# Optimization experiments

Hardware: AMD Instinct MI355X
Metric: run time of the kernel (lower is better)

## Reference

```python
"""Hybrid bidirectional encoder trunk: DEPTH interleaved layers (even layers use multi-head latent attention, odd layers use windowed GQA with ALiBi and sink logits). Every layer also cross-attends into 256 memory tokens and applies a SiLU gate path before one output projection.

Inputs:
  x_prompt (BATCH, SEQ, D_MODEL), x_sample (DEC_BATCH, DEC_SEQ, D_MODEL)
  mem_prompt (BATCH, 256, D_MODEL), mem_sample (DEC_BATCH, 256, D_MODEL)
  weights shared by both request groups.
Outputs: (y_prompt (BATCH, SEQ, D_MODEL), y_sample (DEC_BATCH, DEC_SEQ, D_MODEL)).
"""
import jax, jax.numpy as jnp
from jax import lax

D_MODEL = 1024
BATCH = 8
SEQ = 4096
DEPTH = 2
DEC_BATCH = 4
DEC_SEQ = 4096

N_MEM = 256
MEM_HEADS = 4
MEM_HEAD_DIM = 128
MEM_WIDTH = MEM_HEADS * MEM_HEAD_DIM

MLA_HEADS = 8
MLA_Q_RANK = 384
MLA_KV_RANK = 256
MLA_NOPE = 128
MLA_ROPE = 64
MLA_V = 128
MLA_QK = MLA_NOPE + MLA_ROPE
ROPE_THETA = 10000.0

SWA_HEADS = 16
SWA_KV_HEADS = 2
SWA_HEAD_DIM = 64
SWA_GROUP = SWA_HEADS // SWA_KV_HEADS
WINDOW = 128
BLOCK = 128

MIX_WIDTH = 1024
BRANCH_WIDTH = MIX_WIDTH + MEM_WIDTH
EPS = 1e-6
NEG = -1e30

N_A = (DEPTH + 1) // 2
N_B = DEPTH // 2

IN_A = MLA_Q_RANK + MLA_KV_RANK + MLA_ROPE + MEM_WIDTH + BRANCH_WIDTH
SPLIT_A = (MLA_Q_RANK, MLA_Q_RANK + MLA_KV_RANK, MLA_Q_RANK + MLA_KV_RANK + MLA_ROPE,
           MLA_Q_RANK + MLA_KV_RANK + MLA_ROPE + MEM_WIDTH)
SWA_Q_W = SWA_HEADS * SWA_HEAD_DIM
SWA_KV_W = SWA_KV_HEADS * SWA_HEAD_DIM
IN_B = SWA_Q_W + 2 * SWA_KV_W + MEM_WIDTH + BRANCH_WIDTH
SPLIT_B = (SWA_Q_W, SWA_Q_W + SWA_KV_W, SWA_Q_W + 2 * SWA_KV_W, SWA_Q_W + 2 * SWA_KV_W + MEM_WIDTH)


def rmsnorm(x, g):
    x32 = x.astype(jnp.float32)
    y = x32 * lax.rsqrt(jnp.mean(x32 * x32, axis=-1, keepdims=True) + EPS)
    return (y * g.astype(jnp.float32)).astype(x.dtype)


def rope_tables(seq):
    inv = 1.0 / (ROPE_THETA ** (jnp.arange(0, MLA_ROPE, 2, dtype=jnp.float32) / MLA_ROPE))
    ang = jnp.arange(seq, dtype=jnp.float32)[:, None] * inv[None, :]
    return jnp.cos(ang), jnp.sin(ang)


def apply_rope(x, cos, sin):
    half = x.shape[-1] // 2
    x1, x2 = x[..., :half], x[..., half:]
    c = cos.astype(x.dtype)
    s = sin.astype(x.dtype)
    return jnp.concatenate([x1 * c - x2 * s, x2 * c + x1 * s], axis=-1)


def alibi_slopes(n):
    return 2.0 ** (-8.0 * jnp.arange(1, n + 1, dtype=jnp.float32) / n)


def mla_mixer(c_q, c_kv, k_r, q_a_norm, w_q_b, kv_a_norm, w_kv_b, q_norm, k_norm):
    B, S, _ = c_q.shape
    q = (rmsnorm(c_q, q_a_norm) @ w_q_b).reshape(B, S, MLA_HEADS, MLA_QK)
    kv = (rmsnorm(c_kv, kv_a_norm) @ w_kv_b).reshape(B, S, MLA_HEADS, MLA_NOPE + MLA_V)
    k_nope, v = kv[..., :MLA_NOPE], kv[..., MLA_NOPE:]
    k = jnp.concatenate([k_nope, jnp.broadcast_to(k_r[:, :, None, :], (B, S, MLA_HEADS, MLA_ROPE))], axis=-1)
    q = rmsnorm(q, q_norm)
    k = rmsnorm(k, k_norm)
    cos, sin = rope_tables(S)
    cos, sin = cos[None, :, None, :], sin[None, :, None, :]
    q = jnp.concatenate([q[..., :MLA_NOPE], apply_rope(q[..., MLA_NOPE:], cos, sin)], axis=-1)
    k = jnp.concatenate([k[..., :MLA_NOPE], apply_rope(k[..., MLA_NOPE:], cos, sin)], axis=-1)
    nq = S // BLOCK
    qb = q.reshape(B, nq, BLOCK, MLA_HEADS, MLA_QK).transpose(1, 0, 2, 3, 4)
    scale = MLA_QK ** -0.5

    def attend(q_blk):
        s = jnp.einsum('bqhd,bkhd->bhqk', q_blk, k).astype(jnp.float32) * scale
        p = jax.nn.softmax(s, axis=-1).astype(v.dtype)
        return jnp.einsum('bhqk,bkhd->bqhd', p, v)

    o = lax.map(attend, qb)
    return o.transpose(1, 0, 2, 3, 4).reshape(B, S, MLA_HEADS * MLA_V)


def swa_mixer(q, k, v, q_norm, k_norm, sink):
    B, S, _ = q.shape
    q = rmsnorm(q.reshape(B, S, SWA_HEADS, SWA_HEAD_DIM), q_norm)
    k = rmsnorm(k.reshape(B, S, SWA_KV_HEADS, SWA_HEAD_DIM), k_norm)
    v = v.reshape(B, S, SWA_KV_HEADS, SWA_HEAD_DIM)
    nq = S // BLOCK
    pad = ((0, 0), (BLOCK, BLOCK), (0, 0), (0, 0))
    kp = jnp.pad(k, pad)
    vp = jnp.pad(v, pad)
    qb = q.reshape(B, nq, BLOCK, SWA_KV_HEADS, SWA_GROUP, SWA_HEAD_DIM).transpose(1, 0, 2, 3, 4, 5)
    slopes = alibi_slopes(SWA_HEADS).reshape(SWA_KV_HEADS, SWA_GROUP)[None, :, :, None, None]
    sink_l = sink.astype(jnp.float32).reshape(SWA_KV_HEADS, SWA_GROUP)[None, :, :, None, None]
    rel = jnp.arange(3 * BLOCK)[None, :] - BLOCK - jnp.arange(BLOCK)[:, None]
    dist = jnp.abs(rel).astype(jnp.float32)
    in_window = jnp.abs(rel) <= WINDOW
    scale = SWA_HEAD_DIM ** -0.5

    def attend(args):
        i, q_blk = args
        start = i * BLOCK
        k_blk = lax.dynamic_slice_in_dim(kp, start, 3 * BLOCK, axis=1)
        v_blk = lax.dynamic_slice_in_dim(vp, start, 3 * BLOCK, axis=1)
        key_pos = start - BLOCK + jnp.arange(3 * BLOCK)
        valid = in_window & ((key_pos >= 0) & (key_pos < S))[None, :]
        s = jnp.einsum('bqkgd,bjkd->bkgqj', q_blk, k_blk).astype(jnp.float32) * scale
        s = jnp.where(valid, s - slopes * dist, NEG)
        sk = jnp.broadcast_to(sink_l, s.shape[:-1] + (1,))
        p = jax.nn.softmax(jnp.concatenate([s, sk], axis=-1), axis=-1)[..., :-1]
        return jnp.einsum('bkgqj,bjkd->bqkgd', p.astype(v_blk.dtype), v_blk)

    o = lax.map(attend, (jnp.arange(nq), qb))
    return o.transpose(1, 0, 2, 3, 4, 5).reshape(B, S, SWA_Q_W)


def memory_attention(q, mem, mem_norm, w_mem_kv, q_norm, k_norm):
    B, S, _ = q.shape
    q = rmsnorm(q.reshape(B, S, MEM_HEADS, MEM_HEAD_DIM), q_norm)
    kv = rmsnorm(mem, mem_norm) @ w_mem_kv
    k = rmsnorm(kv[..., :MEM_WIDTH].reshape(B, N_MEM, MEM_HEADS, MEM_HEAD_DIM), k_norm)
    v = kv[..., MEM_WIDTH:].reshape(B, N_MEM, MEM_HEADS, MEM_HEAD_DIM)
    s = jnp.einsum('bshd,bnhd->bhsn', q, k).astype(jnp.float32) * (MEM_HEAD_DIM ** -0.5)
    p = jax.nn.softmax(s, axis=-1).astype(v.dtype)
    return jnp.einsum('bhsn,bnhd->bshd', p, v).reshape(B, S, MEM_WIDTH)


def trunk(x, mem, p):
    for i in range(DEPTH):
        h = rmsnorm(x, p['norm_in'][i])
        j = i // 2
        if i % 2 == 0:
            z = h @ p['a_w_in'][j]
            c_q, c_kv, k_r, q_mem, gate = jnp.split(z, SPLIT_A, axis=-1)
            mix = mla_mixer(c_q, c_kv, k_r, p['a_q_a_norm'][j], p['a_w_q_b'][j],
                            p['a_kv_a_norm'][j], p['a_w_kv_b'][j], p['a_q_norm'][j], p['a_k_norm'][j])
        else:
            z = h @ p['b_w_in'][j]
            q, k, v, q_mem, gate = jnp.split(z, SPLIT_B, axis=-1)
            mix = swa_mixer(q, k, v, p['b_q_norm'][j], p['b_k_norm'][j], p['b_sink'][j])
        mem_o = memory_attention(q_mem, mem, p['mem_norm'][i], p['w_mem_kv'][i],
                                 p['mem_q_norm'][i], p['mem_k_norm'][i])
        branch = jnp.concatenate([mix, mem_o], axis=-1) * jax.nn.silu(gate)
        x = x + branch @ p['w_out'][i]
    return x


def setup_inputs(seed: int = 0) -> dict:
    key = jax.random.key(seed)
    ks = jax.random.split(key, 24)
    f32 = jnp.float32

    def nrm(k, shape, scale):
        return jax.random.normal(k, shape, f32) * scale

    def gain(k, shape):
        return 1.0 + 0.02 * jax.random.normal(k, shape, f32)

    return {
        'x_prompt': nrm(ks[0], (BATCH, SEQ, D_MODEL), 1.0),
        'x_sample': nrm(ks[1], (DEC_BATCH, DEC_SEQ, D_MODEL), 1.0),
        'mem_prompt': nrm(ks[2], (BATCH, N_MEM, D_MODEL), 1.0),
        'mem_sample': nrm(ks[3], (DEC_BATCH, N_MEM, D_MODEL), 1.0),
        'norm_in': gain(ks[4], (DEPTH, D_MODEL)),
        'w_out': nrm(ks[5], (DEPTH, BRANCH_WIDTH, D_MODEL), BRANCH_WIDTH ** -0.5),
        'mem_norm': gain(ks[6], (DEPTH, D_MODEL)),
        'w_mem_kv': nrm(ks[7], (DEPTH, D_MODEL, 2 * MEM_WIDTH), D_MODEL ** -0.5),
        'mem_q_norm': gain(ks[8], (DEPTH, MEM_HEAD_DIM)),
        'mem_k_norm': gain(ks[9], (DEPTH, MEM_HEAD_DIM)),
        'a_w_in': nrm(ks[10], (N_A, D_MODEL, IN_A), D_MODEL ** -0.5),
        'a_q_a_norm': gain(ks[11], (N_A, MLA_Q_RANK)),
        'a_w_q_b': nrm(ks[12], (N_A, MLA_Q_RANK, MLA_HEADS * MLA_QK), MLA_Q_RANK ** -0.5),
        'a_kv_a_norm': gain(ks[13], (N_A, MLA_KV_RANK)),
        'a_w_kv_b': nrm(ks[14], (N_A, MLA_KV_RANK, MLA_HEADS * (MLA_NOPE + MLA_V)), MLA_KV_RANK ** -0.5),
        'a_q_norm': gain(ks[15], (N_A, MLA_QK)),
        'a_k_norm': gain(ks[16], (N_A, MLA_QK)),
        'b_w_in': nrm(ks[17], (N_B, D_MODEL, IN_B), D_MODEL ** -0.5),
        'b_q_norm': gain(ks[18], (N_B, SWA_HEAD_DIM)),
        'b_k_norm': gain(ks[19], (N_B, SWA_HEAD_DIM)),
        'b_sink': nrm(ks[20], (N_B, SWA_HEADS), 0.5),
    }


def reference(x_prompt, x_sample, mem_prompt, mem_sample, norm_in, w_out, mem_norm, w_mem_kv,
              mem_q_norm, mem_k_norm, a_w_in, a_q_a_norm, a_w_q_b, a_kv_a_norm, a_w_kv_b,
              a_q_norm, a_k_norm, b_w_in, b_q_norm, b_k_norm, b_sink):
    p = {
        'norm_in': norm_in, 'w_out': w_out, 'mem_norm': mem_norm, 'w_mem_kv': w_mem_kv,
        'mem_q_norm': mem_q_norm, 'mem_k_norm': mem_k_norm,
        'a_w_in': a_w_in, 'a_q_a_norm': a_q_a_norm, 'a_w_q_b': a_w_q_b, 'a_kv_a_norm': a_kv_a_norm,
        'a_w_kv_b': a_w_kv_b, 'a_q_norm': a_q_norm, 'a_k_norm': a_k_norm,
        'b_w_in': b_w_in, 'b_q_norm': b_q_norm, 'b_k_norm': b_k_norm, 'b_sink': b_sink,
    }
    y_prompt = trunk(x_prompt, mem_prompt, p)
    y_sample = trunk(x_sample, mem_sample, p)
    return (y_prompt, y_sample)
```

## Files before the change

### kernel.hip

```cpp
#include <hip/hip_runtime.h>
#include <hip/hip_bf16.h>
#include <hip/hip_cooperative_groups.h>
#include <cstdio>
#include <cstdint>
namespace cg = cooperative_groups;

#ifndef MK_COOP
#define MK_COOP 1
#endif

using bf16   = __hip_bfloat16;
using bf16x8 = __attribute__((ext_vector_type(8))) short;
using s16x4  = __attribute__((ext_vector_type(4))) short;
using f32x16 = __attribute__((ext_vector_type(16))) float;
using f32x4  = __attribute__((ext_vector_type(4))) float;
using u32x4  = __attribute__((ext_vector_type(4))) unsigned;
using u32x2  = __attribute__((ext_vector_type(2))) unsigned;
using bf2_t  = __attribute__((ext_vector_type(2))) __bf16;
#define DEVI __device__ __forceinline__
typedef const __attribute__((address_space(4))) float* cfloat_p;
#define SBAR() __builtin_amdgcn_sched_barrier(0)
#define LAUNDER_TID(tid) int tid = threadIdx.x; asm volatile("" : "+v"(tid))
#define LAUNDER_PTR(ptr) asm volatile("" : "+s"(ptr))

constexpr int NTOK = 49152, SEQ = 4096, NPROMPT_TOK = 32768;
constexpr int NMEMROW = 3072, NPROMPT_MEM = 2048;
constexpr float EPS = 1e-6f;
constexpr float LOG2E = 1.4426950408889634f;

constexpr size_t MiB = 1ull << 20;
constexpr size_t WA_BYTES = 2816ull * 1024 * 2, WB_BYTES = 3328ull * 1024 * 2, WO_BYTES = 1024ull * 1536 * 2, WM_BYTES = 1024ull * 1024 * 2;
constexpr size_t WQ_BYTES = 1536ull * 384 * 2, WKV_BYTES = 2048ull * 256 * 2, MEMKV_BYTES = 3072ull * 1024 * 2;
constexpr size_t OFF_WA = 0;
constexpr size_t OFF_WB = OFF_WA + WA_BYTES;
constexpr size_t OFF_WO = OFF_WB + WB_BYTES;
constexpr size_t OFF_WM = OFF_WO + 2 * WO_BYTES;
constexpr size_t OFF_WQ = OFF_WM + 2 * WM_BYTES;
constexpr size_t OFF_WKV = OFF_WQ + WQ_BYTES;
constexpr size_t OFF_MEMKV = OFF_WKV + WKV_BYTES;
constexpr size_t OFF_MEMB = OFF_MEMKV + 2 * MEMKV_BYTES;
constexpr size_t OFF_SS0 = OFF_MEMB + 3072ull * 1024 * 2;
constexpr size_t OFF_SS1 = OFF_SS0 + NTOK * 4ull;
constexpr size_t OFF_SSM = OFF_SS1 + NTOK * 4ull;
constexpr size_t OFF_ROPE = OFF_SSM + NMEMROW * 4ull;
constexpr size_t OFF_W_END = OFF_ROPE + 2ull * 4096 * 32 * 4;
constexpr size_t OFF_BAR = 60 * MiB - 4096;
static_assert(OFF_W_END <= OFF_BAR, "weight region overflow");
constexpr size_t OFF_XB = 60 * MiB, OFF_Q0 = 60 * MiB, OFF_K0 = 204 * MiB, OFF_V0 = 348 * MiB, OFF_ZA = 446 * MiB, OFF_MEMO0 = 446 * MiB;
constexpr size_t OFF_X1B = 204 * MiB, OFF_Z1A = 60 * MiB, OFF_KN = 180 * MiB, OFF_MEMO1 = 204 * MiB, OFF_Z1B = 300 * MiB;
constexpr size_t WS_NEED = 512 * MiB;

struct Params {
  const float *x_prompt, *x_sample, *mem_prompt, *mem_sample, *norm_in, *w_out, *mem_norm, *w_mem_kv, *mem_q_norm, *mem_k_norm;
  const float *a_w_in, *a_q_a_norm, *a_w_q_b, *a_kv_a_norm, *a_w_kv_b, *a_q_norm, *a_k_norm, *b_w_in, *b_q_norm, *b_k_norm, *b_sink;
  float* out; char* ws;
};

extern __shared__ __attribute__((aligned(16))) char g_smem[];
constexpr int LDS_BYTES = 131072;

DEVI int crow(int r, int hi) { return (r & 3) + 8 * (r >> 2) + 4 * hi; }
DEVI unsigned cvtpk(float lo, float hi) { unsigned r; asm volatile("v_cvt_pk_bf16_f32 %0, %1, %2" : "=v"(r) : "v"(lo), "v"(hi)); return r; }
DEVI float bflo(unsigned w) { return __uint_as_float(w << 16); }
DEVI float bfhi(unsigned w) { return __uint_as_float(w & 0xffff0000u); }
DEVI float swap_sum(float v) { auto rr = __builtin_amdgcn_permlane32_swap(__float_as_uint(v), __float_as_uint(v), false, false); return __uint_as_float(rr[0]) + __uint_as_float(rr[1]); }
DEVI float swap_max(float v) { auto rr = __builtin_amdgcn_permlane32_swap(__float_as_uint(v), __float_as_uint(v), false, false); return fmaxf(__uint_as_float(rr[0]), __uint_as_float(rr[1])); }
#define PK4(P, BASE, OUT) do { unsigned a0_ = cvtpk(P[BASE + 0], P[BASE + 1]), a1_ = cvtpk(P[BASE + 2], P[BASE + 3]);   \
    unsigned b0_ = cvtpk(P[BASE + 4], P[BASE + 5]), b1_ = cvtpk(P[BASE + 6], P[BASE + 7]);                              \
    auto r0_ = __builtin_amdgcn_permlane32_swap(a0_, b0_, false, false); auto r1_ = __builtin_amdgcn_permlane32_swap(a1_, b1_, false, false); \
    u32x4 w_ = {r0_[0], r1_[0], r0_[1], r1_[1]}; OUT = __builtin_bit_cast(bf16x8, w_); } while (0)
DEVI const float* x_row(const Params& p, int tok) { return tok < NPROMPT_TOK ? p.x_prompt + (size_t)tok * 1024 : p.x_sample + (size_t)(tok - NPROMPT_TOK) * 1024; }
DEVI const float* mem_row(const Params& p, int r) { return r < NPROMPT_MEM ? p.mem_prompt + (size_t)r * 1024 : p.mem_sample + (size_t)(r - NPROMPT_MEM) * 1024; }
DEVI int remap_tile(int it) {
  const int G = gridDim.x, b = blockIdx.x;
  return (G & 7) ? it * G + b : it * G + (b & 7) * (G >> 3) + (b >> 3);
}

DEVI void wt_job(const float* __restrict__ W, const float* __restrict__ g, bf16* __restrict__ out, int K, int N, int Npad, long gt, long gsz) {
  const int nq = Npad >> 2; const long total = (long)nq * (K >> 3);
  for (long i = gt; i < total; i += gsz) {
    const int n4 = (int)(i % nq) << 2; const int k0 = (int)(i / nq) << 3;
    f32x4 v[8];
    if (n4 < N) {
#pragma unroll
      for (int j = 0; j < 8; ++j) { v[j] = *reinterpret_cast<const f32x4*>(W + (size_t)(k0 + j) * N + n4); const float gj = g ? g[k0 + j] : 1.f; v[j][0] *= gj; v[j][1] *= gj; v[j][2] *= gj; v[j][3] *= gj; }
    } else {
#pragma unroll
      for (int j = 0; j < 8; ++j) v[j] = f32x4{0.f, 0.f, 0.f, 0.f};
    }
#pragma unroll
    for (int c = 0; c < 4; ++c)
      *reinterpret_cast<u32x4*>(out + (size_t)(n4 + c) * K + k0) = u32x4{cvtpk(v[0][c], v[1][c]), cvtpk(v[2][c], v[3][c]), cvtpk(v[4][c], v[5][c]), cvtpk(v[6][c], v[7][c])};
  }
}
DEVI void row_job4(const Params& p, int r0, int lane) {
  char* ws = p.ws;
  f32x4 v[4][4];
#pragma unroll
  for (int k = 0; k < 4; ++k) { const int r = r0 + k;
    const float* src = r < NTOK ? x_row(p, r) : mem_row(p, r - NTOK);
#pragma unroll
    for (int i = 0; i < 2; ++i) { v[k][2 * i] = *reinterpret_cast<const f32x4*>(src + lane * 8 + 512 * i); v[k][2 * i + 1] = *reinterpret_cast<const f32x4*>(src + lane * 8 + 512 * i + 4); } }
#pragma unroll
  for (int k = 0; k < 4; ++k) { const int r = r0 + k;
    bf16* dst = r < NTOK ? (bf16*)(ws + OFF_XB) + (size_t)r * 1024 : (bf16*)(ws + OFF_MEMB) + (size_t)(r - NTOK) * 1024;
    float ss = 0.f;
#pragma unroll
    for (int i = 0; i < 2; ++i) { const f32x4 a = v[k][2 * i], c = v[k][2 * i + 1];
      ss += a[0] * a[0] + a[1] * a[1] + a[2] * a[2] + a[3] * a[3] + c[0] * c[0] + c[1] * c[1] + c[2] * c[2] + c[3] * c[3];
      *reinterpret_cast<u32x4*>(dst + lane * 8 + 512 * i) = u32x4{cvtpk(a[0], a[1]), cvtpk(a[2], a[3]), cvtpk(c[0], c[1]), cvtpk(c[2], c[3])}; }
#pragma unroll
    for (int o = 32; o > 0; o >>= 1) ss += __shfl_xor(ss, o, 64);
    if (lane == 0) { if (r < NTOK) ((float*)(ws + OFF_SS0))[r] = ss; else ((float*)(ws + OFF_SSM))[r - NTOK] = ss; }
  }
}
DEVI void phase_prep(const Params& p) {
  char* ws = p.ws; LAUNDER_TID(tid);
  const long gt = (long)blockIdx.x * 512 + tid, gsz = (long)gridDim.x * 512;
  wt_job(p.a_w_in, p.norm_in, (bf16*)(ws + OFF_WA), 1024, 2752, 2816, gt, gsz);
  wt_job(p.b_w_in, p.norm_in + 1024, (bf16*)(ws + OFF_WB), 1024, 3328, 3328, gt, gsz);
  wt_job(p.w_out, nullptr, (bf16*)(ws + OFF_WO), 1536, 1024, 1024, gt, gsz);
  wt_job(p.w_out + 1536 * 1024, nullptr, (bf16*)(ws + OFF_WO + WO_BYTES), 1536, 1024, 1024, gt, gsz);
  wt_job(p.w_mem_kv, p.mem_norm, (bf16*)(ws + OFF_WM), 1024, 1024, 1024, gt, gsz);
  wt_job(p.w_mem_kv + 1024 * 1024, p.mem_norm + 1024, (bf16*)(ws + OFF_WM + WM_BYTES), 1024, 1024, 1024, gt, gsz);
  wt_job(p.a_w_q_b, p.a_q_a_norm, (bf16*)(ws + OFF_WQ), 384, 1536, 1536, gt, gsz);
  wt_job(p.a_w_kv_b, p.a_kv_a_norm, (bf16*)(ws + OFF_WKV), 256, 2048, 2048, gt, gsz);
  float* rc = (float*)(ws + OFF_ROPE); float* rs = rc + 4096 * 32;
  for (long i = gt; i < 4096 * 32; i += gsz) {
    const int pos = (int)(i >> 5), f = (int)(i & 31);
    const float inv = exp2f(-(float)f * (13.287712379549449f / 32.f));
    float rev = (float)pos * inv * 0.15915494309189535f; rev -= floorf(rev);
    rc[i] = __builtin_amdgcn_cosf(rev); rs[i] = __builtin_amdgcn_sinf(rev);
  }
  float* ss1 = (float*)(ws + OFF_SS1);
  for (long i = gt; i < NTOK; i += gsz) ss1[i] = 0.f;
  const int wid = tid >> 6, lane = tid & 63;
  const int nw = gridDim.x * 8;
  for (int r = (blockIdx.x * 8 + wid) * 4; r < NTOK + NMEMROW; r += nw * 4) row_job4(p, r, lane);
}

enum { G_Z0 = 0, G_MKV0 = 1, G_MKV1 = 2, G_OUT0 = 3, G_Z1 = 4, G_OUT1 = 5 };
constexpr int BK = 64, HALF = 128, HT = HALF * BK;
DEVI int lds_byte(int r, int c) { int st = (r >> 4) * 2 + (c >> 5), rr = r & 15, cc = c & 31, ob = rr * 64 + cc * 2; return st * 1024 + (ob ^ (((ob >> 9) & 1) << 5)); }
DEVI void stage_rc(int b, int& R, int& C) { int st = b / 1024, sb = b % 1024, swz = sb ^ (((sb >> 9) & 1) << 5); R = (st >> 1) * 16 + swz / 64; C = (st & 1) * 32 + (swz % 64) / 2; }

template <int MODE> DEVI const bf16* a_ptr(const Params& p, int kt, int& lda) {
  char* ws = p.ws; const int k = kt * 64;
  if constexpr (MODE == G_Z0) { lda = 1024; return (const bf16*)(ws + OFF_XB) + k; }
  else if constexpr (MODE == G_MKV0 || MODE == G_MKV1) { lda = 1024; return (const bf16*)(ws + OFF_MEMB) + k; }
  else if constexpr (MODE == G_Z1) { lda = 1024; return (const bf16*)(ws + OFF_X1B) + k; }
  else if constexpr (MODE == G_OUT0) {
    if (k < 1024) { lda = 1536; return (const bf16*)(ws + OFF_Q0) + (k >> 7) * 192 + (k & 127); }
    lda = 512; return (const bf16*)(ws + OFF_MEMO0) + (k - 1024);
  } else {
    if (k < 1024) { lda = 1280; return (const bf16*)(ws + OFF_Z1A) + k; }
    lda = 512; return (const bf16*)(ws + OFF_MEMO1) + (k - 1024);
  }
}

template <int MODE>
DEVI void gemm_tile(const Params& p, int pm, int pn) {
  constexpr int K = (MODE == G_OUT0 || MODE == G_OUT1) ? 1536 : 1024;
  constexpr int nt = K / BK;
  char* ws = p.ws; LAUNDER_TID(tid);
  const bf16* Bt = (const bf16*)(ws + (MODE == G_Z0 ? OFF_WA : MODE == G_MKV0 ? OFF_WM : MODE == G_MKV1 ? OFF_WM + WM_BYTES : MODE == G_OUT0 ? OFF_WO : MODE == G_Z1 ? OFF_WB : OFF_WO + WO_BYTES));
  bf16* shm = (bf16*)g_smem;
  const int brow = pm * 256, bcol = pn * 256;
#define SA(b, h) (shm + ((b) * 2 + (h)) * HT)
#define SB(b, h) (shm + (4 + (b) * 2 + (h)) * HT)
#define STAGE_B(P, half, kt) do { const bf16* _g = Bt + (size_t)(bcol + (half) * HALF) * K + (size_t)(kt) * BK;              \
    _Pragma("unroll") for (int _i = 0; _i < 2; ++_i)                                                                          \
      __builtin_amdgcn_global_load_lds((const unsigned*)(_g + ((st_rc[_i] & 255) * K + (st_rc[_i] >> 8))), (unsigned*)((char*)(P) + tid * 16 + _i * 8192), 16, 0, 0); } while (0)
#define STAGE_A(P, half, kt) do { int _lda; const bf16* _g = a_ptr<MODE>(p, (kt), _lda) + (size_t)(brow + (half) * HALF) * _lda; \
    _Pragma("unroll") for (int _i = 0; _i < 2; ++_i)                                                                          \
      __builtin_amdgcn_global_load_lds((const unsigned*)(_g + ((st_rc[_i] & 255) * _lda + (st_rc[_i] >> 8))), (unsigned*)((char*)(P) + tid * 16 + _i * 8192), 16, 0, 0); } while (0)
#define LDA(dst, b, h) for (int m = 0; m < 4; ++m) for (int k = 0; k < 2; ++k) \
    dst[m][k] = *reinterpret_cast<const bf16x8*>((char*)SA(b, h) + lds_byte(wr * 64 + m * 16 + fr, k * 32 + fq * 8))
#define LDB(dst, b, h) for (int n = 0; n < 2; ++n) for (int k = 0; k < 2; ++k) \
    dst[n][k] = *reinterpret_cast<const bf16x8*>((char*)SB(b, h) + lds_byte(wc * 32 + n * 16 + fr, k * 32 + fq * 8))
#define MMA(ai, bj, At_, Bt_) do { __builtin_amdgcn_s_setprio(1); \
    for (int m = 0; m < 4; ++m) for (int n = 0; n < 2; ++n) for (int k = 0; k < 2; ++k) \
      acc[ai][bj][m][n] = __builtin_amdgcn_mfma_f32_16x16x32_bf16(Bt_[n][k], At_[m][k], acc[ai][bj][m][n], 0, 0, 0); \
    __builtin_amdgcn_s_setprio(0); } while (0)
#define WAIT_V(n) asm volatile("s_waitcnt vmcnt(" #n ")" ::: "memory")
#define WAIT_L(n) asm volatile("s_waitcnt lgkmcnt(" #n ")" ::: "memory")
#define BAR __builtin_amdgcn_s_barrier()
  const int wid = tid >> 6, lane = tid & 63, wr = wid >> 2, wc = wid & 3, fr = lane & 15, fq = lane >> 4;
  f32x4 acc[2][2][4][2] = {};
  bf16x8 At[4][2], B0[2][2], B1[2][2];
  int st_rc[2];
#pragma unroll
  for (int i = 0; i < 2; ++i) { int r_, c_; stage_rc(tid * 16 + i * 8192, r_, c_); st_rc[i] = r_ | (c_ << 8); }
  __syncthreads();
  STAGE_B(SB(0, 0), 0, 0); STAGE_A(SA(0, 0), 0, 0);
  STAGE_B(SB(0, 1), 1, 0); STAGE_A(SA(0, 1), 1, 0);
  if (wr == 1) BAR;
  WAIT_V(4); BAR;
  STAGE_B(SB(1, 0), 0, 1); STAGE_A(SA(1, 0), 0, 1); STAGE_B(SB(1, 1), 1, 1);
  WAIT_V(6); BAR;
// ... 536 lines not shown
                         (const bf16*)p.out + tok0 * 2048 + 512 + h * 128, 2048, Q, 1536, SEQ, nullptr, negM);
}
template <int L> DEVI void mem_item(const Params& p, int t, float negM) {
  char* ws = p.ws; const int qb = t & 15, hm = (t >> 4) & 3, b = t >> 6;
  const size_t tok0 = (size_t)b * SEQ + qb * 256;
  const bf16* zb = (L == 0 ? (const bf16*)p.out : (const bf16*)(ws + OFF_Z1B)) + tok0 * 2048;
  const bf16* kv = (const bf16*)(ws + OFF_MEMKV + (size_t)L * MEMKV_BYTES) + (size_t)b * 256 * 1024 + hm * 128;
  bf16* mo = (bf16*)(ws + (L == 0 ? OFF_MEMO0 : OFF_MEMO1)) + tok0 * 512 + hm * 128;
  attn_dense<128, true>(zb + hm * 128, 2048, kv, 1024, kv + 512, 1024, zb + 512 + 1024 + hm * 128, 2048, mo, 512, 256, p.mem_q_norm + L * 128, negM);
}
DEVI float softmax_shift(const float* __restrict__ gq, const float* __restrict__ gk, int n) {
  float mq = 0.f, mk = 0.f;
  cfloat_p cq = (cfloat_p)(uintptr_t)gq, ck = (cfloat_p)(uintptr_t)gk;
  for (int i = 0; i < n; ++i) { mq = fmaxf(mq, fabsf(cq[i])); mk = fmaxf(mk, fabsf(ck[i])); }
  return -LOG2E * sqrtf((float)n) * mq * mk;
}
DEVI void phase_attn0(const Params& p) {
  const float negM_mla = softmax_shift(p.a_q_norm, p.a_k_norm, 192), negM_mem = softmax_shift(p.mem_q_norm, p.mem_k_norm, 128);
  constexpr int NJ = 1536 + 768;
  for (int it = 0;; ++it) {
    const int t = remap_tile(it); if (it * (int)gridDim.x >= NJ) break; if (t >= NJ) continue;
    if (t < 1536) mla_item(p, t, negM_mla); else mem_item<0>(p, t - 1536, negM_mem);
  }
}

DEVI void phase_knorm(const Params& p) {
  char* ws = p.ws; const bf16* z = (const bf16*)(ws + OFF_Z1A); bf16* kn = (bf16*)(ws + OFF_KN);
  LAUNDER_TID(tid);
  const long gt = (long)blockIdx.x * 512 + tid, gsz = (long)gridDim.x * 512;
  for (long i = gt; i < (long)NTOK * 16; i += gsz) {
    const long tok = i >> 4; const int c = (int)(i & 15) * 8;
    const u32x4 w = *reinterpret_cast<const u32x4*>(z + tok * 1280 + 1024 + c);
    float v[8]; float ss = 0.f;
#pragma unroll
    for (int j = 0; j < 4; ++j) { v[2 * j] = bflo(w[j]); v[2 * j + 1] = bfhi(w[j]); ss += v[2 * j] * v[2 * j] + v[2 * j + 1] * v[2 * j + 1]; }
    ss += __shfl_xor(ss, 1, 64); ss += __shfl_xor(ss, 2, 64); ss += __shfl_xor(ss, 4, 64);
    const float rr = rsqrtf(ss * (1.f / 64.f) + EPS);
    const int d = c & 63;
#pragma unroll
    for (int j = 0; j < 8; ++j) v[j] *= rr * p.b_k_norm[d + j];
    *reinterpret_cast<u32x4*>(kn + tok * 128 + c) = u32x4{cvtpk(v[0], v[1]), cvtpk(v[2], v[3]), cvtpk(v[4], v[5]), cvtpk(v[6], v[7])};
  }
}

constexpr int v_rd_off64(int d0, int ks, int half) { return ((2 * ks + half) * 2 + d0) * 512; }
template <int KS> DEVI void pv_ks64(f32x16* o, int vb, bf16x8 pa) {
  const s16x4 l0 = tr_read<v_rd_off64(0, KS, 0)>(vb), h0 = tr_read<v_rd_off64(0, KS, 1)>(vb), l1 = tr_read<v_rd_off64(1, KS, 0)>(vb), h1 = tr_read<v_rd_off64(1, KS, 1)>(vb);
  asm volatile("s_waitcnt lgkmcnt(0)" ::: "memory"); SBAR();
#define PKV(L, H) (bf16x8){L[0], L[1], L[2], L[3], H[0], H[1], H[2], H[3]}
  o[0] = __builtin_amdgcn_mfma_f32_32x32x16_bf16(pa, PKV(l0, h0), o[0], 0, 0, 0);
  o[1] = __builtin_amdgcn_mfma_f32_32x32x16_bf16(pa, PKV(l1, h1), o[1], 0, 0, 0);
#undef PKV
}
DEVI void swa_item(const Params& p, int t, float bound2) {
  char* ws = p.ws; LAUNDER_PTR(ws); char* lds = g_smem;
  const int qc = t & 127, kvh = (t >> 7) & 1, b = t >> 8;
  LAUNDER_TID(tid); const int wid = tid >> 6, lane = tid & 63, r32 = lane & 31, hi = lane >> 5;
  const int hq = kvh * 8 + wid, i0 = qc * 32; const size_t tokb = (size_t)b * SEQ;
  bf16* z1a = (bf16*)(ws + OFF_Z1A); const bf16* kn = (const bf16*)(ws + OFF_KN); const bf16* z1b = (const bf16*)(ws + OFF_Z1B);
  char* K_lds = lds; char* V_lds = lds + 5 * 8192; float* li_l = (float*)(lds + 10 * 8192) + wid * 64;
  const int ts0 = (i0 - 128) & ~63;
  const int jlo = ts0 < 0 ? (-ts0) >> 6 : 0, jhi = min(5, (SEQ - ts0) >> 6);
  __syncthreads();
  {
    const int krow = tid >> 3, kch = (tid & 7) ^ ((krow >> 1) & 7);
    const int st = tid >> 5, kk = (st >> 1) * 8 + ((tid >> 2) & 7), vk = (kk & ~0xC) | ((kk & 4) << 1) | ((kk & 8) >> 1), vcol = (st & 1) * 32 + (tid & 3) * 8;
    const bf16* kg = kn + (tokb + ts0 + krow) * 128 + kvh * 64 + kch * 8;
    const bf16* vg = z1a + (tokb + ts0 + vk) * 1280 + 1152 + kvh * 64 + vcol;
    for (int j = jlo; j < jhi; ++j) {
      __builtin_amdgcn_global_load_lds((const unsigned*)(kg + (size_t)j * 64 * 128), (unsigned*)(K_lds + j * 8192 + tid * 16), 16, 0, 0);
      __builtin_amdgcn_global_load_lds((const unsigned*)(vg + (size_t)j * 64 * 1280), (unsigned*)(V_lds + j * 8192 + tid * 16), 16, 0, 0);
    }
  }
  const bf16* Gw = z1b + (tokb + i0) * 2048 + 512 + hq * 64 + r32;
  unsigned gpk[16];
#pragma unroll
  for (int r = 0; r < 16; ++r) { const int orow = crow(r, hi);
    const unsigned g0 = *reinterpret_cast<const unsigned short*>(Gw + (size_t)orow * 2048), g1 = *reinterpret_cast<const unsigned short*>(Gw + (size_t)orow * 2048 + 32);
    gpk[r] = g0 | (g1 << 16); }
  bf16* Qw = z1a + (tokb + i0 + r32) * 1280 + hq * 64;
  bf16x8 qr[4];
  { float ss = 0.f; u32x4 u[4];
#pragma unroll
    for (int d0 = 0; d0 < 4; ++d0) { u[d0] = *reinterpret_cast<const u32x4*>(Qw + d0 * 16 + hi * 8);
#pragma unroll
      for (int j = 0; j < 4; ++j) { const float a = bflo(u[d0][j]), c = bfhi(u[d0][j]); ss += a * a + c * c; } }
    ss = swap_sum(ss);
    const float rq = rsqrtf(ss * (1.f / 64.f) + EPS) * (0.125f * LOG2E);
#pragma unroll
    for (int d0 = 0; d0 < 4; ++d0) { u32x4 w;
      const f32x4 g0 = *reinterpret_cast<const f32x4*>(p.b_q_norm + d0 * 16 + hi * 8), g1 = *reinterpret_cast<const f32x4*>(p.b_q_norm + d0 * 16 + hi * 8 + 4);
      w[0] = cvtpk(bflo(u[d0][0]) * rq * g0[0], bfhi(u[d0][0]) * rq * g0[1]); w[1] = cvtpk(bflo(u[d0][1]) * rq * g0[2], bfhi(u[d0][1]) * rq * g0[3]);
      w[2] = cvtpk(bflo(u[d0][2]) * rq * g1[0], bfhi(u[d0][2]) * rq * g1[1]); w[3] = cvtpk(bflo(u[d0][3]) * rq * g1[2], bfhi(u[d0][3]) * rq * g1[3]);
      qr[d0] = __builtin_bit_cast(bf16x8, w); }
  }
  const float slope2 = exp2f(-0.5f * (float)(hq + 1)) * LOG2E, sink2 = p.b_sink[hq] * LOG2E;
  const float negM = -fmaxf(bound2, sink2);
  float l_reg = 0.f;
  f32x16 o[2] = {};
  const int vb0 = (int)(uintptr_t)V_lds + v_rd_base(lane);
  const int query = i0 + r32;
  asm volatile("s_waitcnt vmcnt(0)" ::: "memory"); __syncthreads();
  for (int j = jlo; j < jhi; ++j) {
    const int ts = ts0 + 64 * j; const char* Kt = K_lds + j * 8192;
    f32x16 p0, p1;
#pragma unroll
    for (int r = 0; r < 16; ++r) { p0[r] = negM; p1[r] = negM; }
#pragma unroll
    for (int d0 = 0; d0 < 4; ++d0) { const int ch = d0 * 2 + hi;
      const bf16x8 b0 = *reinterpret_cast<const bf16x8*>(Kt + swz128(r32, ch));
      const bf16x8 b1 = *reinterpret_cast<const bf16x8*>(Kt + swz128(32 + r32, ch));
      p0 = __builtin_amdgcn_mfma_f32_32x32x16_bf16(b0, qr[d0], p0, 0, 0, 0);
      p1 = __builtin_amdgcn_mfma_f32_32x32x16_bf16(b1, qr[d0], p1, 0, 0, 0); }
    const float fb0 = (float)(ts - query + 4 * hi), fb1 = fb0 + 32.f;
    const bool full = (ts - (i0 + 31) >= -128) && (ts + 63 - i0 <= 128);
    float ps = 0.f;
    if (full) {
#pragma unroll
      for (int r = 0; r < 16; ++r) { const float off = (float)((r & 3) + 8 * (r >> 2));
        p0[r] = __builtin_amdgcn_exp2f(fmaf(-slope2, fabsf(fb0 + off), p0[r]));
        p1[r] = __builtin_amdgcn_exp2f(fmaf(-slope2, fabsf(fb1 + off), p1[r]));
        ps += p0[r] + p1[r]; }
    } else {
#pragma unroll
      for (int r = 0; r < 16; ++r) { const float off = (float)((r & 3) + 8 * (r >> 2));
        const float e0 = fabsf(fb0 + off), e1 = fabsf(fb1 + off);
        p0[r] = e0 <= 128.f ? __builtin_amdgcn_exp2f(fmaf(-slope2, e0, p0[r])) : 0.f;
        p1[r] = e1 <= 128.f ? __builtin_amdgcn_exp2f(fmaf(-slope2, e1, p1[r])) : 0.f;
        ps += p0[r] + p1[r]; }
    }
    l_reg += ps;
    const int vb = vb0 + j * 8192; bf16x8 pa;
    PK4(p0, 0, pa); pv_ks64<0>(o, vb, pa); PK4(p0, 8, pa); pv_ks64<1>(o, vb, pa);
    PK4(p1, 0, pa); pv_ks64<2>(o, vb, pa); PK4(p1, 8, pa); pv_ks64<3>(o, vb, pa);
  }
  l_reg = swap_sum(l_reg) + __builtin_amdgcn_exp2f(sink2 + negM);
  if (hi == 0) li_l[r32] = l_reg; asm volatile("s_waitcnt lgkmcnt(0)" ::: "memory");
  bf16* Ow = z1a + (tokb + i0) * 1280 + hq * 64 + r32;
#pragma unroll
  for (int r = 0; r < 16; ++r) { const int orow = crow(r, hi); const float rl = __builtin_amdgcn_rcpf(li_l[orow]);
    Ow[(size_t)orow * 1280] = __float2bfloat16(o[0][r] * rl * silu_f(bflo(gpk[r])));
    Ow[(size_t)orow * 1280 + 32] = __float2bfloat16(o[1][r] * rl * silu_f(bfhi(gpk[r])));
  }
}
DEVI void phase_attn1(const Params& p) {
  const float negM_mem = softmax_shift(p.mem_q_norm + 128, p.mem_k_norm + 128, 128), bound2_swa = -softmax_shift(p.b_q_norm, p.b_k_norm, 64);
  constexpr int NJ = 3072 + 768;
  for (int it = 0;; ++it) {
    const int t = remap_tile(it); if (it * (int)gridDim.x >= NJ) break; if (t >= NJ) continue;
    if (t < 768) mem_item<1>(p, t, negM_mem); else swa_item(p, t - 768, bound2_swa);
  }
}

DEVI void grid_barrier(unsigned* ctr, unsigned target) {
  asm volatile("s_waitcnt vmcnt(0)" ::: "memory");
  __syncthreads();
  if (threadIdx.x == 0) {
    __builtin_amdgcn_fence(__ATOMIC_RELEASE, "agent");
    asm volatile("s_waitcnt vmcnt(0)" ::: "memory");
    (void)__hip_atomic_fetch_add(ctr, 1u, __ATOMIC_RELAXED, __HIP_MEMORY_SCOPE_AGENT);
    unsigned sp = 0;
    while (__hip_atomic_load(ctr, __ATOMIC_RELAXED, __HIP_MEMORY_SCOPE_AGENT) < target) { __builtin_amdgcn_s_sleep(1); if (++sp > (1u << 22)) break; }
    __builtin_amdgcn_fence(__ATOMIC_ACQUIRE, "agent");
    asm volatile("s_waitcnt vmcnt(0)" ::: "memory");
  }
  __syncthreads();
}
template <int PH> DEVI void run_phase(const Params& p) {
  if constexpr (PH == 0) phase_prep(p);
  else if constexpr (PH == 1) phase_gemm1(p);
  else if constexpr (PH == 2) phase_p2(p);
  else if constexpr (PH == 3) phase_attn0(p);
  else if constexpr (PH == 4) phase_gemm_simple<G_OUT0>(p, 4);
  else if constexpr (PH == 5) phase_gemm_simple<G_Z1>(p, 13);
  else if constexpr (PH == 6) phase_knorm(p);
  else if constexpr (PH == 7) phase_attn1(p);
  else phase_gemm_simple<G_OUT1>(p, 4);
}
#if MK_COOP
__global__ __launch_bounds__(512) void mega_coop(Params p) {
  cg::grid_group grid = cg::this_grid();
  unsigned* bctr = (unsigned*)(p.ws + OFF_BAR); const unsigned G = gridDim.x;
  phase_prep(p); grid.sync();
  phase_gemm1(p); grid_barrier(bctr, 1 * G);
  phase_p2(p); grid_barrier(bctr, 2 * G);
  phase_attn0(p); grid_barrier(bctr, 3 * G);
  phase_gemm_simple<G_OUT0>(p, 4); grid_barrier(bctr, 4 * G);
  phase_gemm_simple<G_Z1>(p, 13); grid_barrier(bctr, 5 * G);
  phase_knorm(p); grid_barrier(bctr, 6 * G);
  phase_attn1(p); grid_barrier(bctr, 7 * G);
  phase_gemm_simple<G_OUT1>(p, 4);
}
#endif
template <int PH> __global__ __launch_bounds__(512) void mega_phase(Params p) { run_phase<PH>(p); }

extern "C" void kernel_launch(void* const* d_in, const int* in_sizes, int n_in, void* d_out, int out_size, void* d_ws, size_t ws_size, hipStream_t stream) {
  static int grid = 0;
  if (grid == 0) {
    if (n_in != 21 || out_size != NTOK * 1024 || ws_size < WS_NEED) { fprintf(stderr, "kernel_launch: unexpected shapes n_in %d out %d ws %zu\n", n_in, out_size, ws_size); grid = -1; return; }
    int dev = 0, cus = 0, per_cu = 0;
    (void)hipGetDevice(&dev); (void)hipDeviceGetAttribute(&cus, hipDeviceAttributeMultiprocessorCount, dev);
#if MK_COOP
    (void)hipFuncSetAttribute((const void*)mega_coop, hipFuncAttributeMaxDynamicSharedMemorySize, LDS_BYTES);
    (void)hipOccupancyMaxActiveBlocksPerMultiprocessor(&per_cu, (const void*)mega_coop, 512, LDS_BYTES);
#else
#define SETATTR(PH) (void)hipFuncSetAttribute((const void*)mega_phase<PH>, hipFuncAttributeMaxDynamicSharedMemorySize, LDS_BYTES)
    SETATTR(0); SETATTR(1); SETATTR(2); SETATTR(3); SETATTR(4); SETATTR(5); SETATTR(6); SETATTR(7); SETATTR(8);
    per_cu = 1;
#endif
    if (per_cu < 1) { fprintf(stderr, "kernel_launch: occupancy query says %d blocks/CU\n", per_cu); per_cu = 1; }
    grid = cus * 1;
  }
  if (grid < 0) return;
  { static const int exp_sz[21] = {8*4096*1024, 4*4096*1024, 8*256*1024, 4*256*1024, 2*1024, 2*1536*1024, 2*1024, 2*1024*1024, 2*128, 2*128,
      1024*2752, 384, 384*1536, 256, 256*2048, 192, 192, 1024*3328, 64, 64, 16};
    for (int i = 0; i < 21; ++i) if (in_sizes[i] != exp_sz[i]) { fprintf(stderr, "in_sizes[%d] = %d != %d\n", i, in_sizes[i], exp_sz[i]);
      return; } }
  Params p{};
  const float** pp = (const float**)&p;
  for (int i = 0; i < 21; ++i) pp[i] = (const float*)d_in[i];
  p.out = (float*)d_out; p.ws = (char*)d_ws;
#if MK_COOP
  (void)hipMemsetAsync((char*)d_ws + OFF_BAR, 0, 256, stream);
  void* args[] = {&p};
  hipError_t e = hipLaunchCooperativeKernel((const void*)mega_coop, dim3(grid), dim3(512), args, LDS_BYTES, stream);
  if (e != hipSuccess) fprintf(stderr, "cooperative launch failed: %s (grid %d)\n", hipGetErrorString(e), grid);
#else
#define LAUNCH(PH) hipLaunchKernelGGL(mega_phase<PH>, dim3(grid), dim3(512), LDS_BYTES, stream, p)
  LAUNCH(0); LAUNCH(1); LAUNCH(2); LAUNCH(3); LAUNCH(4); LAUNCH(5); LAUNCH(6); LAUNCH(7); LAUNCH(8);
#endif
}
```

Before: 2.835 ms.

## Replace flat grid barrier with hierarchical per-XCD two-level barrier

Swaps the single global atomic counter barrier between phases for a two-level barrier. Blocks first arrive on a per-XCD counter, and only the last arriver on each XCD touches a top-level counter and generation word. The XCD membership counts are discovered once, at the first barrier, and cached in LDS. The goal is less atomic contention and cross-die traffic on one cache line per barrier. The cost is more complex spin logic, timeout paths and a larger barrier region that must be zeroed before launch.

```diff
diff --git a/kernel.hip b/kernel.hip
--- a/kernel.hip
+++ b/kernel.hip
@@ -44,7 +44,7 @@
 constexpr size_t OFF_SSM = OFF_SS1 + NTOK * 4ull;
 constexpr size_t OFF_ROPE = OFF_SSM + NMEMROW * 4ull;
 constexpr size_t OFF_W_END = OFF_ROPE + 2ull * 4096 * 32 * 4;
-constexpr size_t OFF_BAR = 60 * MiB - 4096;
+constexpr size_t OFF_BAR = 60 * MiB - 16384;
 static_assert(OFF_W_END <= OFF_BAR, "weight region overflow");
 constexpr size_t OFF_XB = 60 * MiB, OFF_Q0 = 60 * MiB, OFF_K0 = 204 * MiB, OFF_V0 = 348 * MiB, OFF_ZA = 446 * MiB, OFF_MEMO0 = 446 * MiB;
 constexpr size_t OFF_X1B = 204 * MiB, OFF_Z1A = 60 * MiB, OFF_KN = 180 * MiB, OFF_MEMO1 = 204 * MiB, OFF_Z1B = 300 * MiB;
@@ -887,17 +887,63 @@
   }
 }
 
-DEVI void grid_barrier(unsigned* ctr, unsigned target) {
+#define XB_TMO      128
+#define XB_XCNT(j)  (256  + 64 * (j))
+#define XB_XSUB(j)  (1280 + 64 * (j))
+#define XB_XGEN(j)  (2304 + 64 * (j))
+#define XB_TOP      3328
+#define XB_TOPGEN   3392
+#define XB_SPIN_CAP (1u << 20)
+#define LAS __attribute__((address_space(3)))
+DEVI unsigned xb_ld(unsigned* p)              { return __hip_atomic_load(p, __ATOMIC_RELAXED, __HIP_MEMORY_SCOPE_AGENT); }
+DEVI unsigned xb_add(unsigned* p, unsigned v) { return __hip_atomic_fetch_add(p, v, __ATOMIC_RELAXED, __HIP_MEMORY_SCOPE_AGENT); }
+DEVI unsigned xb_xcc_id() { return (unsigned)__builtin_amdgcn_s_getreg((3 << 11) | 20) & 0xFu; }
+#define XB_SPIN(cond, bar) do { unsigned _sp = 0; while (cond) { __builtin_amdgcn_s_sleep(1); \
+    if ((++_sp & 255u) == 0u) { if (xb_ld(&(bar)[XB_TMO])) break; if (_sp > XB_SPIN_CAP) { atomicAdd(&(bar)[XB_TMO], 1u); break; } } } } while (0)
+struct XcdBarrier { unsigned* bar; unsigned x; volatile LAS unsigned* st; };
+DEVI XcdBarrier xcd_barrier_post(unsigned* bar, volatile LAS unsigned* st) {
+  XcdBarrier b; b.bar = bar; b.x = xb_xcc_id(); b.st = st;
+  if (threadIdx.x == 0) (void)xb_add(&bar[XB_XCNT(b.x)], 1u);
+  return b;
+}
+DEVI void xcd_barrier_complete(unsigned* bar, unsigned x, unsigned& nloc, unsigned& nx) {
+  const unsigned G = gridDim.x * gridDim.y * gridDim.z;
+  unsigned sum, cnt, mine, sp = 0u;
+  for (;;) {
+    sum = 0u; cnt = 0u; mine = 0u;
+#pragma unroll
+    for (unsigned j = 0; j < 16; ++j) { const unsigned c = xb_ld(&bar[XB_XCNT(j)]); sum += c; cnt += (c > 0u) ? 1u : 0u; mine = (j == x) ? c : mine; }
+    if (sum == G) break;
+    __builtin_amdgcn_s_sleep(1);
+    if ((++sp & 255u) == 0u) { if (xb_ld(&bar[XB_TMO])) break; if (sp > XB_SPIN_CAP) { atomicAdd(&bar[XB_TMO], 1u); break; } }
+  }
+  nloc = mine > 0u ? mine : 1u; nx = cnt > 0u ? cnt : 1u;
+}
+DEVI void xcd_barrier(const XcdBarrier& b) {
   asm volatile("s_waitcnt vmcnt(0)" ::: "memory");
   __syncthreads();
   if (threadIdx.x == 0) {
-    __builtin_amdgcn_fence(__ATOMIC_RELEASE, "agent");
-    asm volatile("s_waitcnt vmcnt(0)" ::: "memory");
-    (void)__hip_atomic_fetch_add(ctr, 1u, __ATOMIC_RELAXED, __HIP_MEMORY_SCOPE_AGENT);
-    unsigned sp = 0;
-    while (__hip_atomic_load(ctr, __ATOMIC_RELAXED, __HIP_MEMORY_SCOPE_AGENT) < target) { __builtin_amdgcn_s_sleep(1); if (++sp > (1u << 22)) break; }
-    __builtin_amdgcn_fence(__ATOMIC_ACQUIRE, "agent");
-    asm volatile("s_waitcnt vmcnt(0)" ::: "memory");
+    unsigned* bar = b.bar;
+    __builtin_amdgcn_s_waitcnt(0);
+    unsigned nloc = b.st[0], nx = b.st[1];
+    if (nloc == 0u) { xcd_barrier_complete(bar, b.x, nloc, nx); b.st[0] = nloc; b.st[1] = nx; }
+    const unsigned old = xb_add(&bar[XB_XSUB(b.x)], 1u);
+    const unsigned gen = old / nloc;
+    if (old + 1u == (gen + 1u) * nloc) {
+      __builtin_amdgcn_fence(__ATOMIC_RELEASE, "agent");
+      asm volatile("s_waitcnt vmcnt(0)" ::: "memory");
+      const unsigned og = xb_add(&bar[XB_TOP], 1u);
+      const unsigned tg = og / nx;
+      if (og + 1u == (tg + 1u) * nx) xb_add(&bar[XB_TOPGEN], 1u);
+      else XB_SPIN(xb_ld(&bar[XB_TOPGEN]) == tg, bar);
+      __builtin_amdgcn_fence(__ATOMIC_ACQUIRE, "agent");
+      xb_add(&bar[XB_XGEN(b.x)], 1u);
+      asm volatile("s_waitcnt vmcnt(0)" ::: "memory");
+    } else {
+      XB_SPIN(xb_ld(&bar[XB_XGEN(b.x)]) == gen, bar);
+      __builtin_amdgcn_fence(__ATOMIC_ACQUIRE, "agent");
+      asm volatile("s_waitcnt vmcnt(0)" ::: "memory");
+    }
   }
   __syncthreads();
 }
@@ -915,15 +961,19 @@
 #if MK_COOP
 __global__ __launch_bounds__(512) void mega_coop(Params p) {
   cg::grid_group grid = cg::this_grid();
-  unsigned* bctr = (unsigned*)(p.ws + OFF_BAR); const unsigned G = gridDim.x;
-  phase_prep(p); grid.sync();
-  phase_gemm1(p); grid_barrier(bctr, 1 * G);
-  phase_p2(p); grid_barrier(bctr, 2 * G);
-  phase_attn0(p); grid_barrier(bctr, 3 * G);
-  phase_gemm_simple<G_OUT0>(p, 4); grid_barrier(bctr, 4 * G);
-  phase_gemm_simple<G_Z1>(p, 13); grid_barrier(bctr, 5 * G);
-  phase_knorm(p); grid_barrier(bctr, 6 * G);
-  phase_attn1(p); grid_barrier(bctr, 7 * G);
+  __shared__ uint4 xb_words;
+  if (threadIdx.x == 0) xb_words = uint4{0u, 0u, 0u, 0u};
+  __syncthreads();
+  const XcdBarrier xb = xcd_barrier_post((unsigned*)(p.ws + OFF_BAR), (volatile LAS unsigned*)&xb_words);
+  if (p.ws == nullptr) grid.sync();
+  phase_prep(p); xcd_barrier(xb);
+  phase_gemm1(p); xcd_barrier(xb);
+  phase_p2(p); xcd_barrier(xb);
+  phase_attn0(p); xcd_barrier(xb);
+  phase_gemm_simple<G_OUT0>(p, 4); xcd_barrier(xb);
+  phase_gemm_simple<G_Z1>(p, 13); xcd_barrier(xb);
+  phase_knorm(p); xcd_barrier(xb);
+  phase_attn1(p); xcd_barrier(xb);
   phase_gemm_simple<G_OUT1>(p, 4);
 }
 #endif
@@ -956,7 +1006,7 @@
   for (int i = 0; i < 21; ++i) pp[i] = (const float*)d_in[i];
   p.out = (float*)d_out; p.ws = (char*)d_ws;
 #if MK_COOP
-  (void)hipMemsetAsync((char*)d_ws + OFF_BAR, 0, 256, stream);
+  (void)hipMemsetAsync((char*)d_ws + OFF_BAR, 0, 16384, stream);
   void* args[] = {&p};
   hipError_t e = hipLaunchCooperativeKernel((const void*)mega_coop, dim3(grid), dim3(512), args, LDS_BYTES, stream);
   if (e != hipSuccess) fprintf(stderr, "cooperative launch failed: %s (grid %d)\n", hipGetErrorString(e), grid);
```

Result: faster. 2.755 ms (-2.8%).
